# Kernel optimization log

Hardware: AMD Instinct MI355X
Metric: run time of the kernel (lower is better)

## Reference

```python
"""Two layers of a chunk-causal hybrid encoder trunk with parallel head groups.

Each layer: h = RMSNorm_pre(x); one combined input projection whose columns are
partitioned among three token mixers (gMLP spatial gating, RetNet retention,
FoX forgetting attention); each branch output is multiplied by a SiLU gate of
the branch width; branch outputs are concatenated over head groups and passed
through one output projection; the post-RMSNorm of that is added to x.

Inputs:
  x            (BATCH, SEQ, D_MODEL)
  pre_gain     (DEPTH, D_MODEL)
  post_gain    (DEPTH, D_MODEL)
  w_in         (DEPTH, D_MODEL, D_IN)
  b_forget     (DEPTH, F_HEADS)
  a_norm_gain  (DEPTH, A_GROUPS, HEAD_DIM)
  a_spatial_w  (DEPTH, A_GROUPS, A_BLOCK, A_BLOCK)
  a_spatial_b  (DEPTH, A_GROUPS, A_BLOCK)
  w_out        (DEPTH, D_MIX, D_MODEL)
Output: (BATCH, SEQ, D_MODEL)
"""
import jax, jax.numpy as jnp
from jax import lax

D_MODEL = 1024
BATCH = 8
SEQ = 4096
DEPTH = 2

CHUNK = 64
HEAD_DIM = 64
D_MIX = D_MODEL
A_WIDTH = D_MIX // 4
R_WIDTH = 3 * D_MIX // 8
F_WIDTH = 3 * D_MIX // 8
A_GROUPS = A_WIDTH // HEAD_DIM
R_HEADS = R_WIDTH // HEAD_DIM
F_HEADS = F_WIDTH // HEAD_DIM
A_BLOCK = 128
Q_BLOCK = 128
ROPE_THETA = 10000.0
EPS = 1e-6

A_COLS = 3 * A_WIDTH
R_COLS = 4 * R_WIDTH
F_COLS = 4 * F_WIDTH + F_HEADS
D_IN = A_COLS + R_COLS + F_COLS


def _rms_norm(x, gain):
    xf = x.astype(jnp.float32)
    y = xf * lax.rsqrt(jnp.mean(xf * xf, axis=-1, keepdims=True) + EPS)
    return (y * gain.astype(jnp.float32)).astype(x.dtype)


def _layer_norm(x, gain=None):
    xf = x.astype(jnp.float32)
    mu = jnp.mean(xf, axis=-1, keepdims=True)
    var = jnp.mean(jnp.square(xf - mu), axis=-1, keepdims=True)
    y = (xf - mu) * lax.rsqrt(var + EPS)
    if gain is not None:
        y = y * gain.astype(jnp.float32)
    return y.astype(x.dtype)


def _rope(x):
    s, d = x.shape[1], x.shape[3]
    half = d // 2
    inv = ROPE_THETA ** (-jnp.arange(half, dtype=jnp.float32) / half)
    ang = jnp.arange(s, dtype=jnp.float32)[:, None] * inv[None, :]
    cos = jnp.cos(ang)[:, None, :].astype(x.dtype)
    sin = jnp.sin(ang)[:, None, :].astype(x.dtype)
    x1, x2 = x[..., :half], x[..., half:]
    return jnp.concatenate([x1 * cos - x2 * sin, x1 * sin + x2 * cos], axis=-1)


def _spatial_gating(u, v, ln_gain, w_s, b_s):
    b, s, _ = v.shape
    v = _layer_norm(v.reshape(b, s, A_GROUPS, HEAD_DIM), ln_gain)
    v = v.reshape(b, s // A_BLOCK, A_BLOCK, A_GROUPS, HEAD_DIM)
    pos = jnp.arange(A_BLOCK)
    allowed = (pos[None, :] // CHUNK) <= (pos[:, None] // CHUNK)
    w = jnp.where(allowed[None], w_s, jnp.zeros_like(w_s))
    mixed = jnp.einsum('gij,bnjgc->bnigc', w, v) + b_s.T[:, :, None]
    return u * mixed.reshape(b, s, A_WIDTH)


def _retention(q, k, v):
    b, s, h, d = q.shape
    nc = s // CHUNK
    dt = v.dtype
    q = _rope(q) * (d ** -0.5)
    k = _rope(k)
    log_gamma = jnp.log(1.0 - jnp.exp2(-5.0 - jnp.arange(h, dtype=jnp.float32)))
    pos = jnp.arange(CHUNK, dtype=jnp.float32)
    dist = jnp.abs(pos[:, None] - pos[None, :])
    intra_decay = jnp.exp(log_gamma[:, None, None] * dist).astype(dt)
    k_decay = jnp.exp(log_gamma[None, :] * (CHUNK - 1 - pos)[:, None]).astype(dt)
    q_decay = jnp.exp(log_gamma[None, :] * (pos + 1.0)[:, None]).astype(dt)
    chunk_decay = jnp.exp(log_gamma * CHUNK).astype(dt)
    qc = q.reshape(b, nc, CHUNK, h, d)
    kc = k.reshape(b, nc, CHUNK, h, d)
    vc = v.reshape(b, nc, CHUNK, h, d)
    scores = jnp.einsum('bnihd,bnjhd->bnhij', qc, kc) * intra_decay
    intra = jnp.einsum('bnhij,bnjhe->bnihe', scores, vc)
    kv = jnp.einsum('bnjhd,bnjhe->nbhde', kc * k_decay[:, :, None], vc)

    def step(state, kv_c):
        return state * chunk_decay[:, None, None] + kv_c, state

    _, s_prev = lax.scan(step, jnp.zeros((b, h, d, d), dt), kv)
    cross = jnp.einsum('bnihd,nbhde->bnihe', qc * q_decay[:, :, None], s_prev)
    out = (intra + cross).reshape(b, s, h, d)
    return _layer_norm(out)


def _forgetting_attention(q, k, v, f_logit):
    b, s, h, d = q.shape
    scale = d ** -0.5
    cum_f = jnp.cumsum(jax.nn.log_sigmoid(f_logit.astype(jnp.float32)), axis=1)
    cum_f = jnp.transpose(cum_f, (0, 2, 1))
    outs = []
    for i in range(s // Q_BLOCK):
        q0, q1 = i * Q_BLOCK, (i + 1) * Q_BLOCK
        qb = q[:, q0:q1]
        kb = k[:, :q1]
        vb = v[:, :q1]
        logits = jnp.einsum('bqhd,bkhd->bhqk', qb, kb).astype(jnp.float32) * scale
        logits = logits + cum_f[:, :, q0:q1, None] - cum_f[:, :, None, :q1]
        qpos = q0 + jnp.arange(Q_BLOCK)
        kpos = jnp.arange(q1)
        causal = kpos[None, :] <= qpos[:, None]
        logits = jnp.where(causal, logits, -jnp.inf)
        p = jax.nn.softmax(logits, axis=-1).astype(v.dtype)
        outs.append(jnp.einsum('bhqk,bkhd->bqhd', p, vb))
    return jnp.concatenate(outs, axis=1)


def _hybrid_layer(x, pre_g, post_g, w_in, b_f, a_ln_g, a_ws, a_bs, w_out):
    b, s, _ = x.shape
    h = _rms_norm(x, pre_g)
    z = jnp.einsum('bsd,de->bse', h, w_in)
    a_z, r_z, f_z = jnp.split(z, [A_COLS, A_COLS + R_COLS], axis=-1)

    a_u, a_v, a_g = jnp.split(a_z, 3, axis=-1)
    a_out = _spatial_gating(jax.nn.gelu(a_u), jax.nn.gelu(a_v), a_ln_g, a_ws, a_bs) * jax.nn.silu(a_g)

    r_q, r_k, r_v, r_g = jnp.split(r_z, 4, axis=-1)
    hs = (b, s, R_HEADS, HEAD_DIM)
    r_out = _retention(r_q.reshape(hs), r_k.reshape(hs), r_v.reshape(hs)).reshape(b, s, R_WIDTH)
    r_out = r_out * jax.nn.silu(r_g)

    f_q, f_k, f_v, f_g, f_lg = jnp.split(
        f_z, [F_WIDTH, 2 * F_WIDTH, 3 * F_WIDTH, 4 * F_WIDTH], axis=-1)
    hs = (b, s, F_HEADS, HEAD_DIM)
    f_out = _forgetting_attention(f_q.reshape(hs), f_k.reshape(hs), f_v.reshape(hs), f_lg + b_f)
    f_out = f_out.reshape(b, s, F_WIDTH) * jax.nn.silu(f_g)

    y = jnp.concatenate([a_out, r_out, f_out], axis=-1)
    o = jnp.einsum('bse,ed->bsd', y, w_out)
    return x + _rms_norm(o, post_g)


def setup_inputs(seed: int = 0) -> dict:
    key = jax.random.key(seed)
    ks = jax.random.split(key, 9)
    f32 = jnp.float32
    x = jax.random.normal(ks[0], (BATCH, SEQ, D_MODEL), f32)
    pre_gain = 1.0 + 0.02 * jax.random.normal(ks[1], (DEPTH, D_MODEL), f32)
    post_gain = 1.0 + 0.02 * jax.random.normal(ks[2], (DEPTH, D_MODEL), f32)
    w_in = jax.random.normal(ks[3], (DEPTH, D_MODEL, D_IN), f32) * (D_MODEL ** -0.5)
    b_forget = 3.0 + 0.5 * jax.random.normal(ks[4], (DEPTH, F_HEADS), f32)
    a_norm_gain = 1.0 + 0.02 * jax.random.normal(ks[5], (DEPTH, A_GROUPS, HEAD_DIM), f32)
    a_spatial_w = jax.random.normal(ks[6], (DEPTH, A_GROUPS, A_BLOCK, A_BLOCK), f32) * (A_BLOCK ** -0.5)
    a_spatial_b = 1.0 + 0.02 * jax.random.normal(ks[7], (DEPTH, A_GROUPS, A_BLOCK), f32)
    w_out = jax.random.normal(ks[8], (DEPTH, D_MIX, D_MODEL), f32) * (D_MIX ** -0.5)
    return {"x": x, "pre_gain": pre_gain, "post_gain": post_gain, "w_in": w_in,
            "b_forget": b_forget, "a_norm_gain": a_norm_gain, "a_spatial_w": a_spatial_w,
            "a_spatial_b": a_spatial_b, "w_out": w_out}


def reference(x, pre_gain, post_gain, w_in, b_forget, a_norm_gain, a_spatial_w, a_spatial_b, w_out):
    for l in range(DEPTH):
        x = _hybrid_layer(x, pre_gain[l], post_gain[l], w_in[l], b_forget[l],
                          a_norm_gain[l], a_spatial_w[l], a_spatial_b[l], w_out[l])
    return x
```

## Files before the change

### kernel.hip

```cpp
#include <hip/hip_runtime.h>
#include <hip/hip_cooperative_groups.h>
#include <cstdint>
#include <cstdio>
namespace cg = cooperative_groups;

#ifndef PROBE_PH
#define PROBE_PH -1
#endif
#ifndef MEGA
#define MEGA 1
#endif

#define DI __device__ __forceinline__
typedef unsigned short bf16_t;
typedef short bf16x8 __attribute__((ext_vector_type(8)));
typedef short s16x4 __attribute__((ext_vector_type(4)));
typedef float f32x4 __attribute__((ext_vector_type(4)));
typedef float f32x16 __attribute__((ext_vector_type(16)));

constexpr int NB = 8, SEQ = 4096, DM = 1024, NTOK = NB * SEQ, DIN = 3846, ZLD = 3072, NPAD = 3968;
constexpr int NTHREADS = 256;
constexpr float EPS = 1e-6f;
constexpr float LOG2E = 1.4426950408889634f;
constexpr float SKIP_T = 40.f;
constexpr int C_AU = 0, C_AV = 256, C_AG = 512, C_RQ = 768, C_RK = 1152, C_RG = 1536, C_FQ = 1920, C_FK = 2304, C_FG = 2688;
constexpr int LDS_MAIN = 2 * 2 * 128 * 72 * 2;
constexpr int LDS_BYTES = LDS_MAIN + 64;

struct Params {
    const float *x, *pre_g, *post_g, *w_in, *b_f, *a_ng, *a_sw, *a_sb, *w_out;
    float* out;
    bf16_t *WinT, *WoutT, *WsA, *hb, *z, *y, *vTf, *vTr, *x1b;
    bf16_t* o;
    float *kv, *lf, *cf, *rope, *kn;
    unsigned* ctr;
    unsigned* bar;
    int never;
    int pad0;
};

constexpr size_t WS_CTR = 0;
constexpr size_t WS_BAR = 256;
constexpr size_t WS_WINT = 256 + 16384;
constexpr size_t WS_WOUTT = WS_WINT + (size_t)2 * NPAD * 1024 * 2;
constexpr size_t WS_WSA = WS_WOUTT + (size_t)2 * 1024 * 1024 * 2;
constexpr size_t WS_ROPE = WS_WSA + (size_t)2 * 4 * 128 * 128 * 2;
constexpr size_t WS_LF = WS_ROPE + (size_t)4096 * 32 * 2 * 4;
constexpr size_t WS_CF = WS_LF + (size_t)48 * 4096 * 4;
constexpr size_t WS_VTF = WS_CF + (size_t)48 * 4096 * 4;
constexpr size_t WS_VTR = WS_VTF + (size_t)48 * 64 * 4096 * 2;
constexpr size_t WS_HB = WS_VTR + (size_t)48 * 64 * 4096 * 2;
constexpr size_t WS_Y = WS_HB + (size_t)NTOK * 1024 * 2;
constexpr size_t WS_KV = WS_Y + (size_t)NTOK * 1024 * 2;
constexpr size_t WS_Z = WS_KV + (size_t)3072 * 4096 * 4;
constexpr size_t WS_X1B = WS_Z + (size_t)NTOK * ZLD * 2;
constexpr size_t WS_KN = WS_X1B + (size_t)NTOK * 1024 * 2;
constexpr size_t WS_END = WS_KN + 16384;

DI int ltid() { int t = threadIdx.x; asm volatile("" : "+v"(t)); return t; }
DI float bf2f(unsigned v) { return __uint_as_float(v << 16); }
typedef __bf16 bf16v2_t __attribute__((ext_vector_type(2)));
typedef float f32x2_t __attribute__((ext_vector_type(2)));
DI unsigned pk2(float lo, float hi) { const f32x2_t v = {lo, hi}; return __builtin_bit_cast(unsigned, __builtin_convertvector(v, bf16v2_t)); }
DI bf16_t f2bf(float x) { return (bf16_t)(pk2(x, 0.f) & 0xffffu); }
DI float lo_f(unsigned w) { return __uint_as_float(w << 16); }
DI float hi_f(unsigned w) { return __uint_as_float(w & 0xffff0000u); }
DI int crow(int reg, int h) { return (reg & 3) + 8 * (reg >> 2) + 4 * h; }
#define IDX4(jj) ((lane + 64 * ((jj) >> 1)) * 2 + ((jj) & 1))
DI float wave_sum(float v) {
#pragma unroll
    for (int o = 1; o < 64; o <<= 1) v += __shfl_xor(v, o);
    return v;
// ... 62 lines not shown
            const unsigned tg = og / nx;
            if (og + 1u == (tg + 1u) * nx) xb_add(&bar[XB_TOPGEN], 1u);
            else XB_SPIN(xb_ld(&bar[XB_TOPGEN]) == tg, bar);
            __builtin_amdgcn_fence(__ATOMIC_ACQUIRE, "agent");
            xb_add(&bar[XB_XGEN(b.x)], 1u);
            asm volatile("s_waitcnt vmcnt(0)" ::: "memory");
        } else {
            XB_SPIN(xb_ld(&bar[XB_XGEN(b.x)]) == gen, bar);
            __builtin_amdgcn_fence(__ATOMIC_ACQUIRE, "agent");
            asm volatile("s_waitcnt vmcnt(0)" ::: "memory");
        }
    }
    __syncthreads();
}

DI void transpose_item(const float* __restrict__ W, int N, int NP, bf16_t* __restrict__ WT, int item, float* scr) {
    const int tid = ltid();
    const int nblk = NP / 64, kb = item / nblk, nb = item % nblk, k0 = kb * 64, n0 = nb * 64;
#pragma unroll
    for (int i = 0; i < 16; ++i) {
        const int kk = i * 4 + (tid >> 6), nn = tid & 63;
        scr[kk * 65 + nn] = (n0 + nn < N) ? W[(size_t)(k0 + kk) * N + n0 + nn] : 0.f;
    }
    __syncthreads();
    const int n = tid >> 2, c = tid & 3;
    uint4 o0, o1;
    const float* s = scr + (c * 16) * 65 + n;
    o0.x = pk2(s[0 * 65], s[1 * 65]); o0.y = pk2(s[2 * 65], s[3 * 65]); o0.z = pk2(s[4 * 65], s[5 * 65]); o0.w = pk2(s[6 * 65], s[7 * 65]);
    o1.x = pk2(s[8 * 65], s[9 * 65]); o1.y = pk2(s[10 * 65], s[11 * 65]); o1.z = pk2(s[12 * 65], s[13 * 65]); o1.w = pk2(s[14 * 65], s[15 * 65]);
    uint4* dst = (uint4*)(WT + (size_t)(n0 + n) * 1024 + k0 + c * 16);
    dst[0] = o0; dst[1] = o1;
    __syncthreads();
}

DI void rms_row_to_bf16(const float* xrow, const float* gain, bf16_t* orow, int lane) {
    f32x4 v[4]; float ss = 0.f;
#pragma unroll
    for (int j = 0; j < 4; ++j) { v[j] = ((const f32x4*)xrow)[lane + 64 * j]; ss += (v[j].x * v[j].x + v[j].y * v[j].y) + (v[j].z * v[j].z + v[j].w * v[j].w); }
    const float rstd = rsqrtf(wave_sum(ss) * (1.f / 1024.f) + EPS);
#pragma unroll
    for (int j = 0; j < 4; ++j) {
        const f32x4 g = ((const f32x4*)gain)[lane + 64 * j];
        uint2 w; w.x = pk2(v[j].x * rstd * g.x, v[j].y * rstd * g.y); w.y = pk2(v[j].z * rstd * g.z, v[j].w * rstd * g.w);
        ((uint2*)orow)[lane + 64 * j] = w;
    }
}

constexpr int I_IN = 16 * (NPAD / 64), I_OUT = 16 * 16;
DI void wt_item(const Params& p, int l, int it, float* scr) {
    if (it < I_IN) transpose_item(p.w_in + (size_t)l * 1024 * DIN, DIN, NPAD, p.WinT + (size_t)l * NPAD * 1024, it, scr);
    else transpose_item(p.w_out + (size_t)l * 1024 * 1024, 1024, 1024, p.WoutT + (size_t)l * 1024 * 1024, it - I_IN, scr);
}
DI void phase0(const Params& p, char* smem) {
    const int tid = ltid(), G = gridDim.x;
    if (blockIdx.x == 0 && tid < 8) p.ctr[tid] = 0u;
    float* scr = (float*)smem;
    for (int it = blockIdx.x; it < I_IN + I_OUT; it += G) wt_item(p, 0, it, scr);
    const int gt = blockIdx.x * NTHREADS + tid, GT = G * NTHREADS;
    for (int idx = gt; idx < 2 * 4 * 128 * 128; idx += GT) {
        const int i = (idx >> 7) & 127, j = idx & 127;
        const float w = p.a_sw[idx];
        p.WsA[idx] = f2bf(((j >> 6) <= (i >> 6)) ? w : 0.f);
    }
    for (int idx = gt; idx < 4096 * 32; idx += GT) {
        const int pos = idx >> 5, i = idx & 31;
// ... 19 lines not shown
        for (int q = 0; q < 2; ++q) {
            const float rstd = rsqrtf(ss[q] * (1.f / 1024.f) + EPS);
#pragma unroll
            for (int j = 0; j < 2; ++j) {
                const f32x4 ga = ((const f32x4*)p.pre_g)[IDX4(2 * j)], gb = ((const f32x4*)p.pre_g)[IDX4(2 * j + 1)], va = v[q][2 * j], vb = v[q][2 * j + 1];
                uint4 w2; w2.x = pk2(va.x * rstd * ga.x, va.y * rstd * ga.y); w2.y = pk2(va.z * rstd * ga.z, va.w * rstd * ga.w);
                w2.z = pk2(vb.x * rstd * gb.x, vb.y * rstd * gb.y); w2.w = pk2(vb.z * rstd * gb.z, vb.w * rstd * gb.w);
                ((uint4*)(p.hb + (size_t)(row + q) * 1024))[lane + 64 * j] = w2;
            }
        }
    }
}

template <int MODE>
DI void gemm_phase(const Params& p, int layer, char* smem) {
    const bf16_t* __restrict__ A = MODE == 0 ? p.hb : p.y;
    const bf16_t* __restrict__ Bt = MODE == 0 ? p.WinT + (size_t)layer * NPAD * 1024 : p.WoutT + (size_t)layer * 1024 * 1024;
    constexpr int NTN = MODE == 0 ? 30 : 8, K = 1024, NKT = K / 64;
    const int ntiles = 256 * NTN;
    bf16_t* As = (bf16_t*)smem;
    bf16_t* Bs = As + 2 * 128 * 72;
    const int tid = ltid(), w = tid >> 6, lane = tid & 63, r = lane & 31, h = lane >> 5, wm = w >> 1, wn = w & 1;
    const bool xmap = (gridDim.x & 7) == 0;
    const int xcd = blockIdx.x & 7, nper = gridDim.x >> 3;
    const int tstart = xmap ? (int)(blockIdx.x >> 3) : (int)blockIdx.x, tend = xmap ? 32 * NTN : ntiles, tstep = xmap ? nper : (int)gridDim.x;
#define TILE_MN(t_, m0_, n0_, nt_) { const int grp_ = (t_) / (8 * NTN), rr_ = (t_) % (8 * NTN); nt_ = rr_ >> 3; m0_ = ((xmap ? xcd * 32 : 0) + grp_ * 8 + (rr_ & 7)) * 128; n0_ = nt_ * 128; }
    int goff[4];
#pragma unroll
    for (int i = 0; i < 4; ++i) { const int R = w * 32 + i * 8 + (lane >> 3); goff[i] = R * K + (((lane & 7) ^ ((R >> 1) & 7)) * 8); }
    LAS unsigned char* lds = (LAS unsigned char*)smem;
#define DMA_SLAB(pa, pb, koff, bufi) { _Pragma("unroll") for (int i_ = 0; i_ < 4; ++i_) { \
// ... 2 lines not shown
    const bf16_t *ga = A, *gb = Bt;
    if (tstart < tend) {
        int m0f, n0f, ntf;
        TILE_MN(tstart, m0f, n0f, ntf)
        ga = A + (size_t)m0f * K; gb = Bt + (size_t)n0f * K;
        DMA_SLAB(ga, gb, 0, 0)
    }
    asm volatile("s_waitcnt vmcnt(0)" ::: "memory");
    __syncthreads();
    const int l15 = lane & 15, q4 = lane >> 4, fsw = (l15 >> 1) & 7;
    for (int t = tstart; t < tend; t += tstep) {
        int m0, n0, nt;
        TILE_MN(t, m0, n0, nt)
        const bf16_t *gan = ga, *gbn = gb;
        if (t + tstep < tend) { int m0n, n0n, ntn; TILE_MN(t + tstep, m0n, n0n, ntn) gan = A + (size_t)m0n * K; gbn = Bt + (size_t)n0n * K; }
        f32x4 acc[4][4];
#pragma unroll
        for (int a = 0; a < 4; ++a)
#pragma unroll
            for (int b = 0; b < 4; ++b) acc[a][b] = (f32x4){0.f, 0.f, 0.f, 0.f};
#pragma unroll
        for (int kt = 0; kt < NKT; ++kt) {
            const int buf = kt & 1;
            if (kt + 1 < NKT) { DMA_SLAB(ga, gb, (kt + 1) * 64, buf ^ 1) } else { DMA_SLAB(gan, gbn, 0, buf ^ 1) }
            const char* as = smem + buf * 32768 + (wm * 64 + l15) * 128;
            const char* bs = smem + buf * 32768 + 16384 + (wn * 64 + l15) * 128;
#pragma unroll
            for (int kk = 0; kk < 2; ++kk) {
                const int co = ((4 * kk + q4) ^ fsw) * 16;
                bf16x8 fn[4], fm[4];
#pragma unroll
                for (int t4 = 0; t4 < 4; ++t4) { fn[t4] = *(const bf16x8*)(bs + t4 * 16 * 128 + co); fm[t4] = *(const bf16x8*)(as + t4 * 16 * 128 + co); }
#pragma unroll
                for (int tn = 0; tn < 4; ++tn)
#pragma unroll
                    for (int tm = 0; tm < 4; ++tm) acc[tn][tm] = MFMA16(fn[tn], fm[tm], acc[tn][tm]);
            }
            asm volatile("s_waitcnt vmcnt(0)" ::: "memory");
            __syncthreads();
        }
        ga = gan; gb = gbn;
// ... 18 lines not shown
                if (wn == 0 && q4 < 2) {
#pragma unroll
                    for (int tm = 0; tm < 4; ++tm) {
                        const int tok = m0 + wm * 64 + tm * 16 + l15, b = tok >> 12, sq = tok & 4095;
#pragma unroll
                        for (int u = 0; u < 4; ++u) {
                            const int n = 4 * q4 + u;
                            if (n < 6) p.lf[(size_t)(b * 6 + n) * 4096 + sq] = logsigmoid_f(acc[0][tm][u] + p.b_f[layer * 6 + n]);
                        }
                    }
                }
            } else {
                int kind;
                if (nt < 4) kind = 1; else if (nt < 6) kind = 2; else if (nt < 9) kind = 3; else if (nt < 12) kind = 4; else if (nt < 15) kind = 0;
                else if (nt < 18) kind = 2; else if (nt < 21) kind = 5; else if (nt < 27) kind = 0; else kind = 2;
                if (nt >= 21 && nt < 24) {
                    float mxn = 0.f;
#pragma unroll
                    for (int tm = 0; tm < 4; ++tm) {
                        float ssq = 0.f;
#pragma unroll
                        for (int tn = 0; tn < 4; ++tn)
#pragma unroll
                            for (int i = 0; i < 4; ++i) ssq += acc[tn][tm][i] * acc[tn][tm][i];
                        ssq += __shfl_xor(ssq, 16); ssq += __shfl_xor(ssq, 32);
                        mxn = fmaxf(mxn, ssq);
                    }
#pragma unroll
                    for (int o = 1; o < 16; o <<= 1) mxn = fmaxf(mxn, __shfl_xor(mxn, o));
                    if (lane == 0) p.kn[((m0 >> 12) * 6 + (nt - 21) * 2 + wn) * 64 + (((m0 & 4095) + wm * 64) >> 6)] = sqrtf(mxn);
// ... 18 lines not shown
                        }
                    }
#pragma unroll
                    for (int tn = 0; tn < 4; ++tn) {
                        if (kind == 1) {
#pragma unroll
                            for (int i = 0; i < 4; ++i) acc[tn][tm][i] = gelu_tanh_f(acc[tn][tm][i]);
                        } else if (kind == 2) {
#pragma unroll
                            for (int i = 0; i < 4; ++i) acc[tn][tm][i] = silu_f(acc[tn][tm][i]);
                        } else if (kind == 5) {
#pragma unroll
                            for (int i = 0; i < 4; ++i) acc[tn][tm][i] *= 0.125f * LOG2E;
                        }
                        uint2 v; v.x = pk2(acc[tn][tm][0], acc[tn][tm][1]); v.y = pk2(acc[tn][tm][2], acc[tn][tm][3]);
                        *(uint2*)(Cs + (wm * 64 + tm * 16 + l15) * 136 + wn * 64 + tn * 16 + 4 * q4) = v;
                    }
                    __builtin_amdgcn_sched_barrier(0);
                }
                __syncthreads();
                if ((nt >= 12 && nt < 15) || (nt >= 24 && nt < 27)) {
                    const int n = tid >> 1, mh = tid & 1;
                    const int hd = (nt >= 24 ? nt - 24 : nt - 12) * 2 + (n >> 6), e = n & 63, bb = m0 >> 12, s0 = (m0 & 4095) + mh * 64;
                    bf16_t* dst = (nt >= 24 ? p.vTf : p.vTr) + ((size_t)(bb * 6 + hd) * 64 + e) * 4096 + s0;
                    const bf16_t* src = Cs + (mh * 64) * 136 + n;
#pragma unroll
                    for (int g8 = 0; g8 < 8; ++g8) {
                        uint4 o;
                        o.x = (unsigned)src[(g8 * 8 + 0) * 136] | ((unsigned)src[(g8 * 8 + 1) * 136] << 16);
                        o.y = (unsigned)src[(g8 * 8 + 2) * 136] | ((unsigned)src[(g8 * 8 + 3) * 136] << 16);
                        o.z = (unsigned)src[(g8 * 8 + 4) * 136] | ((unsigned)src[(g8 * 8 + 5) * 136] << 16);
                        o.w = (unsigned)src[(g8 * 8 + 6) * 136] | ((unsigned)src[(g8 * 8 + 7) * 136] << 16);
                        *(uint4*)(dst + g8 * 8) = o;
                    }
                } else {
                    const int n0z = n0 - (nt >= 27 ? 768 : (nt >= 15 ? 384 : 0));
#pragma unroll
                    for (int i = 0; i < 8; ++i) {
                        const int c = tid + i * 256, row = c >> 4, cc = c & 15;
                        *(uint4*)(p.z + (size_t)(m0 + row) * ZLD + n0z + cc * 8) = *(const uint4*)&Cs[row * 136 + cc * 8];
                    }
                }
                __syncthreads();
            }
        }
    }
    if (MODE == 0) {
        const bf16_t* gbl = Bt + (size_t)3840 * K;
// ... 18 lines not shown
                for (int kk = 0; kk < 2; ++kk) {
                    const int co = ((4 * kk + q4) ^ fsw) * 16;
                    const bf16x8 fnl = *(const bf16x8*)(bs + co);
                    const bf16x8 fm0 = *(const bf16x8*)(as + co), fm1 = *(const bf16x8*)(as + 16 * 128 + co);
                    lacc[0] = MFMA16(fnl, fm0, lacc[0]); lacc[1] = MFMA16(fnl, fm1, lacc[1]);
                }
            }
            __syncthreads();
            if (q4 < 2) {
#pragma unroll
                for (int tm = 0; tm < 2; ++tm) {
                    const int tok = m0 + w * 32 + tm * 16 + l15, b = tok >> 12, sq = tok & 4095;
#pragma unroll
                    for (int u = 0; u < 4; ++u) {
                        const int n = 4 * q4 + u;
                        if (n < 6) p.lf[(size_t)(b * 6 + n) * 4096 + sq] = logsigmoid_f(lacc[tm][u] + p.b_f[layer * 6 + n]);
                    }
                }
            }
        }
    }
}

DI void unpack8(const uint4 v, float* f) { f[0] = lo_f(v.x); f[1] = hi_f(v.x); f[2] = lo_f(v.y); f[3] = hi_f(v.y); f[4] = lo_f(v.z); f[5] = hi_f(v.z); f[6] = lo_f(v.w); f[7] = hi_f(v.w); }

DI void abranch_item(const Params& p, int layer, int item, char* smem) {
    const int g = item & 3, nb = (item >> 2) & 31, b = item >> 7;
    const int t0 = b * 4096 + nb * 128;
    bf16_t* vnT = (bf16_t*)smem;
    const int tid = ltid(), w = tid >> 6, lane = tid & 63, r = lane & 31, h = lane >> 5;
    {
// ... 128 lines not shown
    for (int q = 0; q < 16; ++q) st[q] = 0.f;
    const float* kvb = p.kv + (size_t)bh * 64 * 4096 + e_own * 64 + dpart * 16;
#pragma unroll 8
    for (int m = 0; m < seg * 8; ++m) {
        const f32x4* s4 = (const f32x4*)(kvb + (size_t)m * 4096);
#pragma unroll
        for (int i = 0; i < 4; ++i) { const f32x4 t = s4[i]; st[4 * i] = st[4 * i] * cd + t.x; st[4 * i + 1] = st[4 * i + 1] * cd + t.y; st[4 * i + 2] = st[4 * i + 2] * cd + t.z; st[4 * i + 3] = st[4 * i + 3] * cd + t.w; }
    }
    const int lj = tid >> 2, lpart = tid & 3;
    const bf16_t* zr0 = p.z + (size_t)(b * 4096 + seg * 512 + lj) * ZLD + hd * 64 + lpart * 16;
    const bf16_t* vs0 = p.vTr + ((size_t)bh * 64 + lj) * 4096 + seg * 512 + lpart * 16;
    const float* kvs = kvb + (size_t)(seg * 8) * 4096;
    uint4 pq0 = *(const uint4*)(zr0 + C_RQ), pq1 = *(const uint4*)(zr0 + C_RQ + 8), pk0 = *(const uint4*)(zr0 + C_RK), pk1 = *(const uint4*)(zr0 + C_RK + 8);
    uint4 pv0 = *(const uint4*)vs0, pv1 = *(const uint4*)(vs0 + 8);
    f32x4 pkv0 = ((const f32x4*)kvs)[0], pkv1 = ((const f32x4*)kvs)[1], pkv2 = ((const f32x4*)kvs)[2], pkv3 = ((const f32x4*)kvs)[3];
    for (int c = 0; c < 8; ++c) {
        const int n = seg * 8 + c, t0 = b * 4096 + n * 64;
        uint2 sgr[4];
        {
            uint4 s0, s1;
            s0.x = pk2(st[0], st[1]); s0.y = pk2(st[2], st[3]); s0.z = pk2(st[4], st[5]); s0.w = pk2(st[6], st[7]);
            s1.x = pk2(st[8], st[9]); s1.y = pk2(st[10], st[11]); s1.z = pk2(st[12], st[13]); s1.w = pk2(st[14], st[15]);
            *(uint4*)&ST[e_own * 72 + dpart * 16] = s0; *(uint4*)&ST[e_own * 72 + dpart * 16 + 8] = s1;
            const int j = lj, part = lpart;
            const uint4 q0 = pq0, q1 = pq1, k0 = pk0, k1 = pk1, v0 = pv0, v1 = pv1;
            *(uint4*)&Qs[j * 72 + part * 16] = q0; *(uint4*)&Qs[j * 72 + part * 16 + 8] = q1;
            *(uint4*)&Ks[j * 72 + part * 16] = k0; *(uint4*)&Ks[j * 72 + part * 16 + 8] = k1;
            const float qd = expf(lg * (float)(j + 1));
            float qf[16]; unpack8(q0, qf); unpack8(q1, qf + 8);
            uint4 d0, d1;
            d0.x = pk2(qf[0] * qd, qf[1] * qd); d0.y = pk2(qf[2] * qd, qf[3] * qd); d0.z = pk2(qf[4] * qd, qf[5] * qd); d0.w = pk2(qf[6] * qd, qf[7] * qd);
            d1.x = pk2(qf[8] * qd, qf[9] * qd); d1.y = pk2(qf[10] * qd, qf[11] * qd); d1.z = pk2(qf[12] * qd, qf[13] * qd); d1.w = pk2(qf[14] * qd, qf[15] * qd);
            *(uint4*)&Qds[j * 72 + part * 16] = d0; *(uint4*)&Qds[j * 72 + part * 16 + 8] = d1;
            *(uint4*)&VT[j * 72 + part * 16] = v0; *(uint4*)&VT[j * 72 + part * 16 + 8] = v1;
            if (c + 1 < 8) {
                const bf16_t* zr = zr0 + (size_t)(c + 1) * 64 * ZLD;
                pq0 = *(const uint4*)(zr + C_RQ); pq1 = *(const uint4*)(zr + C_RQ + 8); pk0 = *(const uint4*)(zr + C_RK); pk1 = *(const uint4*)(zr + C_RK + 8);
                pv0 = *(const uint4*)(vs0 + (c + 1) * 64); pv1 = *(const uint4*)(vs0 + (c + 1) * 64 + 8);
            }
            {
                const int i_ = (w & 1) * 32 + r, et_ = w >> 1;
                const bf16_t* gsrc = p.z + (size_t)(t0 + i_) * ZLD + C_RG + hd * 64 + et_ * 32 + 4 * h;
#pragma unroll
// ... 5 lines not shown
        {
            const int it = w & 1, jt = w >> 1;
            f32x16 acc = zero16();
#pragma unroll
            for (int ks = 0; ks < 4; ++ks) {
                const bf16x8 a = *(const bf16x8*)&Ks[(jt * 32 + r) * 72 + ks * 16 + h * 8];
                const bf16x8 bb = *(const bf16x8*)&Qs[(it * 32 + r) * 72 + ks * 16 + h * 8];
                acc = MFMA32(a, bb, acc);
            }
            const int i = it * 32 + r;
#pragma unroll
            for (int gq = 0; gq < 4; ++gq) {
                const int j0 = jt * 32 + 8 * gq + 4 * h;
                float pv[4];
#pragma unroll
                for (int u = 0; u < 4; ++u) { const int dd = i - (j0 + u); pv[u] = acc[4 * gq + u] * expf(lg * (float)(dd < 0 ? -dd : dd)); }
                uint2 o; o.x = pk2(pv[0], pv[1]); o.y = pk2(pv[2], pv[3]);
                *(uint2*)&Ps[i * 72 + j0] = o;
            }
        }
        __syncthreads();
        const int it = w & 1, et = w >> 1;
        f32x16 acc = zero16();
#pragma unroll
        for (int ks = 0; ks < 4; ++ks) {
            const bf16x8 a = *(const bf16x8*)&VT[(et * 32 + r) * 72 + ks * 16 + h * 8];
            const bf16x8 bb = *(const bf16x8*)&Ps[(it * 32 + r) * 72 + ks * 16 + h * 8];
            acc = MFMA32(a, bb, acc);
        }
#pragma unroll
        for (int ks = 0; ks < 4; ++ks) {
// ... 19 lines not shown
                const int e0 = et * 32 + 8 * gq + 4 * h;
                const uint2 sg = sgr[gq];
                uint2 o;
                o.x = pk2((acc[4 * gq] - mean) * rstd * lo_f(sg.x), (acc[4 * gq + 1] - mean) * rstd * hi_f(sg.x));
                o.y = pk2((acc[4 * gq + 2] - mean) * rstd * lo_f(sg.y), (acc[4 * gq + 3] - mean) * rstd * hi_f(sg.y));
                *(uint2*)(p.y + (size_t)tok * 1024 + 256 + hd * 64 + e0) = o;
            }
        }
        {
            const f32x4 kq[4] = {pkv0, pkv1, pkv2, pkv3};
#pragma unroll
            for (int i2 = 0; i2 < 4; ++i2) { const f32x4 t = kq[i2]; st[4 * i2] = st[4 * i2] * cd + t.x; st[4 * i2 + 1] = st[4 * i2 + 1] * cd + t.y; st[4 * i2 + 2] = st[4 * i2 + 2] * cd + t.z; st[4 * i2 + 3] = st[4 * i2 + 3] * cd + t.w; }
            if (c + 1 < 8) { const f32x4* s4 = (const f32x4*)(kvs + (size_t)(c + 1) * 4096); pkv0 = s4[0]; pkv1 = s4[1]; pkv2 = s4[2]; pkv3 = s4[3]; }
            __builtin_amdgcn_sched_barrier(0);
        }
        __syncthreads();
    }
}

DI void attn_item(const Params& p, int item, char* smem) {
    const int qb = 15 - item / 48, bh = item % 48, hd = bh % 6, b = bh / 6;
    float* Fall = (float*)smem;
    LAS unsigned char* lds = (LAS unsigned char*)smem;
    const int tid = ltid(), w = tid >> 6, lane = tid & 63, r = lane & 31, h = lane >> 5;
    const int q0w = qb * 256 + w * 64;
    const float* cfb = p.cf + (size_t)bh * 4096;
    const int nkt = 4 * qb + 4;
    const bf16_t* kbase = p.z + (size_t)b * 4096 * ZLD + C_FK + hd * 64;
    const bf16_t* vbase = p.vTf + (size_t)bh * 64 * 4096;
#define ATT_DMA(kt_, s_) { const int ln_ = ltid() & 63; _Pragma("unroll") for (int i_ = 0; i_ < 2; ++i_) { \
        const int R_ = (w * 2 + i_) * 8 + (ln_ >> 3), c_ = ((ln_ & 7) ^ ((R_ >> 1) & 7)) * 8;     \
        __builtin_amdgcn_global_load_lds((const unsigned*)(kbase + (size_t)(kt_) * 64 * ZLD + R_ * ZLD + c_), (LAS unsigned*)(lds + 16384 + (s_) * 16384 + (w * 2 + i_) * 1024), 16, 0, 0); \
// ... 147 lines not shown
        __syncthreads();
        const int it = *s_item;
        __syncthreads();
        if (it >= N_RET + N_ATT + N_A + n_w) break;
        if (it < N_RET) ret_item(p, it, smem);
        else if (it < N_RET + N_ATT) attn_item(p, it - N_RET, smem);
        else if (it < N_RET + N_ATT + N_A) abranch_item(p, layer, it - N_RET - N_ATT, smem);
        else wt_item(p, 1, it - N_RET - N_ATT - N_A, (float*)smem);
        __syncthreads();
    }
}

DI void phase4(const Params& p, int layer, char* smem) {
    const int tid = ltid(), wv = tid >> 6, lane = tid & 63;
    const f32x4* pg = (const f32x4*)(p.post_g + layer * 1024);
    const f32x4* g2 = (const f32x4*)(p.pre_g + 1024);
    for (int row = (blockIdx.x * 4 + wv) * 2; row < NTOK; row += gridDim.x * 8) {
        f32x4 v[2][4], xv[2][4]; float ss[2] = {0.f, 0.f};
#pragma unroll
        for (int q = 0; q < 2; ++q)
#pragma unroll
            for (int j = 0; j < 2; ++j) { const uint4 ow = ((const uint4*)(p.o + (size_t)(row + q) * 1024))[lane + 64 * j]; v[q][2 * j] = (f32x4){lo_f(ow.x), hi_f(ow.x), lo_f(ow.y), hi_f(ow.y)}; v[q][2 * j + 1] = (f32x4){lo_f(ow.z), hi_f(ow.z), lo_f(ow.w), hi_f(ow.w)};
                if (layer == 0) { xv[q][2 * j] = ((const f32x4*)(p.x + (size_t)(row + q) * 1024))[IDX4(2 * j)]; xv[q][2 * j + 1] = ((const f32x4*)(p.x + (size_t)(row + q) * 1024))[IDX4(2 * j + 1)]; }
                else { const uint4 xw = ((const uint4*)(p.x1b + (size_t)(row + q) * 1024))[lane + 64 * j]; xv[q][2 * j] = (f32x4){lo_f(xw.x), hi_f(xw.x), lo_f(xw.y), hi_f(xw.y)}; xv[q][2 * j + 1] = (f32x4){lo_f(xw.z), hi_f(xw.z), lo_f(xw.w), hi_f(xw.w)}; } }
#pragma unroll
        for (int q = 0; q < 2; ++q)
#pragma unroll
            for (int j = 0; j < 4; ++j) ss[q] += (v[q][j].x * v[q][j].x + v[q][j].y * v[q][j].y) + (v[q][j].z * v[q][j].z + v[q][j].w * v[q][j].w);
#pragma unroll
        for (int o = 1; o < 64; o <<= 1) { ss[0] += __shfl_xor(ss[0], o); ss[1] += __shfl_xor(ss[1], o); }
        float s2[2] = {0.f, 0.f};
// ... 1 lines not shown
        for (int q = 0; q < 2; ++q) {
            const float rstd = rsqrtf(ss[q] * (1.f / 1024.f) + EPS);
#pragma unroll
            for (int j = 0; j < 4; ++j) {
                const f32x4 g = pg[IDX4(j)];
                v[q][j] = xv[q][j] + v[q][j] * rstd * g;
                if (layer != 0) ((f32x4*)(p.out + (size_t)(row + q) * 1024))[IDX4(j)] = v[q][j];
                s2[q] += (v[q][j].x * v[q][j].x + v[q][j].y * v[q][j].y) + (v[q][j].z * v[q][j].z + v[q][j].w * v[q][j].w);
            }
        }
        if (layer == 0) {
#pragma unroll
            for (int o = 1; o < 64; o <<= 1) { s2[0] += __shfl_xor(s2[0], o); s2[1] += __shfl_xor(s2[1], o); }
#pragma unroll
            for (int q = 0; q < 2; ++q) {
                const float rstd2 = rsqrtf(s2[q] * (1.f / 1024.f) + EPS);
#pragma unroll
                for (int j = 0; j < 2; ++j) {
                    const f32x4 ga = g2[IDX4(2 * j)], gb = g2[IDX4(2 * j + 1)], va = v[q][2 * j], vb = v[q][2 * j + 1];
                    uint4 wv2; wv2.x = pk2(va.x * rstd2 * ga.x, va.y * rstd2 * ga.y); wv2.y = pk2(va.z * rstd2 * ga.z, va.w * rstd2 * ga.w);
                    wv2.z = pk2(vb.x * rstd2 * gb.x, vb.y * rstd2 * gb.y); wv2.w = pk2(vb.z * rstd2 * gb.z, vb.w * rstd2 * gb.w);
                    ((uint4*)(p.hb + (size_t)(row + q) * 1024))[lane + 64 * j] = wv2;
                    uint4 xw; xw.x = pk2(va.x, va.y); xw.y = pk2(va.z, va.w); xw.z = pk2(vb.x, vb.y); xw.w = pk2(vb.z, vb.w);
                    ((uint4*)(p.x1b + (size_t)(row + q) * 1024))[lane + 64 * j] = xw;
                }
            }
        }
    }
}

template <int PH>
__global__ void __launch_bounds__(NTHREADS, 2) __attribute__((amdgpu_waves_per_eu(2, 2))) k_phase(Params p, int layer) {
    extern __shared__ __attribute__((aligned(16))) char smem[];
    if (PH == 0) phase0(p, smem);
    else if (PH == 1) gemm_phase<0>(p, layer, smem);
    else if (PH == 2) phase2a(p, layer, smem);
    else if (PH == 3) phase2b(p, layer, smem, layer);
// ... 58 lines not shown
        if (per_cu > 2) per_cu = 2;
        grid_blocks = cus * per_cu;
    }
    if (grid_blocks < 0) return;
    Params p{};
    p.x = (const float*)d_in[0]; p.pre_g = (const float*)d_in[1]; p.post_g = (const float*)d_in[2]; p.w_in = (const float*)d_in[3];
    p.b_f = (const float*)d_in[4]; p.a_ng = (const float*)d_in[5]; p.a_sw = (const float*)d_in[6]; p.a_sb = (const float*)d_in[7]; p.w_out = (const float*)d_in[8];
    p.out = (float*)d_out;
    char* ws = (char*)d_ws;
    p.ctr = (unsigned*)(ws + WS_CTR);
    p.bar = (unsigned*)(ws + WS_BAR);
    p.WinT = (bf16_t*)(ws + WS_WINT); p.WoutT = (bf16_t*)(ws + WS_WOUTT); p.WsA = (bf16_t*)(ws + WS_WSA);
    p.rope = (float*)(ws + WS_ROPE); p.lf = (float*)(ws + WS_LF); p.cf = (float*)(ws + WS_CF);
    p.vTf = (bf16_t*)(ws + WS_VTF); p.vTr = (bf16_t*)(ws + WS_VTR);
    p.hb = (bf16_t*)(ws + WS_HB); p.y = (bf16_t*)(ws + WS_Y); p.kv = (float*)(ws + WS_KV);
    p.z = (bf16_t*)(ws + WS_Z); p.kn = (float*)(ws + WS_KN); p.x1b = (bf16_t*)(ws + WS_X1B); p.o = (bf16_t*)(ws + WS_HB);
#if MEGA
    hipMemsetAsync(ws + WS_BAR, 0, XCD_BAR_WORDS * 4, stream);
    void* args[] = {&p};
    hipError_t e = hipLaunchCooperativeKernel((void*)k_mega, dim3(grid_blocks), dim3(NTHREADS), args, LDS_BYTES, stream);
    if (e != hipSuccess) fprintf(stderr, "cooperative launch failed: %s (grid %d)\n", hipGetErrorString(e), grid_blocks);
#else
    const dim3 g(grid_blocks), bl(NTHREADS);
    hipLaunchKernelGGL(k_phase<0>, g, bl, LDS_BYTES, stream, p, 0);
    for (int layer = 0; layer < 2; ++layer) {
        hipLaunchKernelGGL(k_phase<1>, g, bl, LDS_BYTES, stream, p, layer);
        hipLaunchKernelGGL(k_phase<2>, g, bl, LDS_BYTES, stream, p, layer);
        hipLaunchKernelGGL(k_phase<3>, g, bl, LDS_BYTES, stream, p, layer);
        hipLaunchKernelGGL(k_phase<4>, g, bl, LDS_BYTES, stream, p, layer);
        hipLaunchKernelGGL(k_phase<5>, g, bl, LDS_BYTES, stream, p, layer);
    }
// ... 3 lines not shown
```

Before: 1.398 ms.

## Fold layer-1 pre-RMSNorm into input GEMM and transpose V in-tile

For layer 1, the pre-norm gain is folded into the transposed w_in weights. The per-row rstd is stored as a float array and applied to the GEMM accumulator epilogue, so the input GEMM reads x1b directly and phase4 no longer writes a normalized hb copy. For V tiles, the GEMM swaps the A/B LDS operands so the output lands pre-transposed in LDS, which turns the strided scalar gather into 16-byte vector copies. Retention decay factors are also precomputed once per thread instead of calling expf each chunk, and a per-chunk __syncthreads is moved outside the loop. The last change carries a risk of a LDS race.

```diff
diff --git a/kernel.hip b/kernel.hip
--- a/kernel.hip
+++ b/kernel.hip
@@ -32,7 +32,7 @@
     float* out;
     bf16_t *WinT, *WoutT, *WsA, *hb, *z, *y, *vTf, *vTr, *x1b;
     bf16_t* o;
-    float *kv, *lf, *cf, *rope, *kn;
+    float *kv, *lf, *cf, *rope, *kn, *rs;
     unsigned* ctr;
     unsigned* bar;
     int never;
@@ -55,7 +55,8 @@
 constexpr size_t WS_Z = WS_KV + (size_t)3072 * 4096 * 4;
 constexpr size_t WS_X1B = WS_Z + (size_t)NTOK * ZLD * 2;
 constexpr size_t WS_KN = WS_X1B + (size_t)NTOK * 1024 * 2;
-constexpr size_t WS_END = WS_KN + 16384;
+constexpr size_t WS_RS = WS_KN + 16384;
+constexpr size_t WS_END = WS_RS + (size_t)NTOK * 4;
 
 DI int ltid() { int t = threadIdx.x; asm volatile("" : "+v"(t)); return t; }
 DI float bf2f(unsigned v) { return __uint_as_float(v << 16); }
@@ -148,13 +149,13 @@
     __syncthreads();
 }
 
-DI void transpose_item(const float* __restrict__ W, int N, int NP, bf16_t* __restrict__ WT, int item, float* scr) {
+DI void transpose_item(const float* __restrict__ W, int N, int NP, bf16_t* __restrict__ WT, int item, float* scr, const float* __restrict__ gain = nullptr) {
     const int tid = ltid();
     const int nblk = NP / 64, kb = item / nblk, nb = item % nblk, k0 = kb * 64, n0 = nb * 64;
 #pragma unroll
     for (int i = 0; i < 16; ++i) {
         const int kk = i * 4 + (tid >> 6), nn = tid & 63;
-        scr[kk * 65 + nn] = (n0 + nn < N) ? W[(size_t)(k0 + kk) * N + n0 + nn] : 0.f;
+        scr[kk * 65 + nn] = (n0 + nn < N) ? W[(size_t)(k0 + kk) * N + n0 + nn] * (gain ? gain[k0 + kk] : 1.f) : 0.f;
     }
     __syncthreads();
     const int n = tid >> 2, c = tid & 3;
@@ -182,7 +183,7 @@
 
 constexpr int I_IN = 16 * (NPAD / 64), I_OUT = 16 * 16;
 DI void wt_item(const Params& p, int l, int it, float* scr) {
-    if (it < I_IN) transpose_item(p.w_in + (size_t)l * 1024 * DIN, DIN, NPAD, p.WinT + (size_t)l * NPAD * 1024, it, scr);
+    if (it < I_IN) transpose_item(p.w_in + (size_t)l * 1024 * DIN, DIN, NPAD, p.WinT + (size_t)l * NPAD * 1024, it, scr, l == 1 ? p.pre_g + 1024 : nullptr);
     else transpose_item(p.w_out + (size_t)l * 1024 * 1024, 1024, 1024, p.WoutT + (size_t)l * 1024 * 1024, it - I_IN, scr);
 }
 DI void phase0(const Params& p, char* smem) {
@@ -232,7 +233,8 @@
 
 template <int MODE>
 DI void gemm_phase(const Params& p, int layer, char* smem) {
-    const bf16_t* __restrict__ A = MODE == 0 ? p.hb : p.y;
+    const bf16_t* __restrict__ A = MODE == 0 ? (layer == 0 ? p.hb : p.x1b) : p.y;
+    const float* __restrict__ rsp = (MODE == 0 && layer != 0) ? p.rs : nullptr;
     const bf16_t* __restrict__ Bt = MODE == 0 ? p.WinT + (size_t)layer * NPAD * 1024 : p.WoutT + (size_t)layer * 1024 * 1024;
     constexpr int NTN = MODE == 0 ? 30 : 8, K = 1024, NKT = K / 64;
     const int ntiles = 256 * NTN;
@@ -265,6 +267,9 @@
         TILE_MN(t, m0, n0, nt)
         const bf16_t *gan = ga, *gbn = gb;
         if (t + tstep < tend) { int m0n, n0n, ntn; TILE_MN(t + tstep, m0n, n0n, ntn) gan = A + (size_t)m0n * K; gbn = Bt + (size_t)n0n * K; }
+        const bool isv = MODE == 0 && ((nt >= 12 && nt < 15) || (nt >= 24 && nt < 27));
+        const int offm = isv ? 16384 + (wn * 64 + l15) * 128 : (wm * 64 + l15) * 128;
+        const int offn = isv ? (wm * 64 + l15) * 128 : 16384 + (wn * 64 + l15) * 128;
         f32x4 acc[4][4];
 #pragma unroll
         for (int a = 0; a < 4; ++a)
@@ -274,8 +279,8 @@
         for (int kt = 0; kt < NKT; ++kt) {
             const int buf = kt & 1;
             if (kt + 1 < NKT) { DMA_SLAB(ga, gb, (kt + 1) * 64, buf ^ 1) } else { DMA_SLAB(gan, gbn, 0, buf ^ 1) }
-            const char* as = smem + buf * 32768 + (wm * 64 + l15) * 128;
-            const char* bs = smem + buf * 32768 + 16384 + (wn * 64 + l15) * 128;
+            const char* as = smem + buf * 32768 + offm;
+            const char* bs = smem + buf * 32768 + offn;
 #pragma unroll
             for (int kk = 0; kk < 2; ++kk) {
                 const int co = ((4 * kk + q4) ^ fsw) * 16;
@@ -324,6 +329,23 @@
                 int kind;
                 if (nt < 4) kind = 1; else if (nt < 6) kind = 2; else if (nt < 9) kind = 3; else if (nt < 12) kind = 4; else if (nt < 15) kind = 0;
                 else if (nt < 18) kind = 2; else if (nt < 21) kind = 5; else if (nt < 27) kind = 0; else kind = 2;
+                if (rsp) {
+                    if (isv) {
+#pragma unroll
+                        for (int a2 = 0; a2 < 4; ++a2) {
+                            const f32x4 rv = *(const f32x4*)(rsp + m0 + wm * 64 + a2 * 16 + 4 * q4);
+#pragma unroll
+                            for (int b2 = 0; b2 < 4; ++b2) acc[a2][b2] = acc[a2][b2] * rv;
+                        }
+                    } else {
+#pragma unroll
+                        for (int tm = 0; tm < 4; ++tm) {
+                            const float rv = rsp[m0 + wm * 64 + tm * 16 + l15];
+#pragma unroll
+                            for (int tn = 0; tn < 4; ++tn) acc[tn][tm] = acc[tn][tm] * rv;
+                        }
+                    }
+                }
                 if (nt >= 21 && nt < 24) {
                     float mxn = 0.f;
 #pragma unroll
@@ -372,24 +394,20 @@
                             for (int i = 0; i < 4; ++i) acc[tn][tm][i] *= 0.125f * LOG2E;
                         }
                         uint2 v; v.x = pk2(acc[tn][tm][0], acc[tn][tm][1]); v.y = pk2(acc[tn][tm][2], acc[tn][tm][3]);
-                        *(uint2*)(Cs + (wm * 64 + tm * 16 + l15) * 136 + wn * 64 + tn * 16 + 4 * q4) = v;
+                        if (isv) *(uint2*)(Cs + (wn * 64 + tm * 16 + l15) * 136 + wm * 64 + tn * 16 + 4 * q4) = v;
+                        else *(uint2*)(Cs + (wm * 64 + tm * 16 + l15) * 136 + wn * 64 + tn * 16 + 4 * q4) = v;
                     }
                     __builtin_amdgcn_sched_barrier(0);
                 }
                 __syncthreads();
-                if ((nt >= 12 && nt < 15) || (nt >= 24 && nt < 27)) {
-                    const int n = tid >> 1, mh = tid & 1;
-                    const int hd = (nt >= 24 ? nt - 24 : nt - 12) * 2 + (n >> 6), e = n & 63, bb = m0 >> 12, s0 = (m0 & 4095) + mh * 64;
-                    bf16_t* dst = (nt >= 24 ? p.vTf : p.vTr) + ((size_t)(bb * 6 + hd) * 64 + e) * 4096 + s0;
-                    const bf16_t* src = Cs + (mh * 64) * 136 + n;
-#pragma unroll
-                    for (int g8 = 0; g8 < 8; ++g8) {
-                        uint4 o;
-                        o.x = (unsigned)src[(g8 * 8 + 0) * 136] | ((unsigned)src[(g8 * 8 + 1) * 136] << 16);
-                        o.y = (unsigned)src[(g8 * 8 + 2) * 136] | ((unsigned)src[(g8 * 8 + 3) * 136] << 16);
-                        o.z = (unsigned)src[(g8 * 8 + 4) * 136] | ((unsigned)src[(g8 * 8 + 5) * 136] << 16);
-                        o.w = (unsigned)src[(g8 * 8 + 6) * 136] | ((unsigned)src[(g8 * 8 + 7) * 136] << 16);
-                        *(uint4*)(dst + g8 * 8) = o;
+                if (isv) {
+                    const int te = ltid();
+#pragma unroll
+                    for (int i = 0; i < 8; ++i) {
+                        const int c = te + i * 256, n = c >> 4, cc = c & 15;
+                        const int hd = (nt >= 24 ? nt - 24 : nt - 12) * 2 + (n >> 6), e = n & 63;
+                        bf16_t* dst = (nt >= 24 ? p.vTf : p.vTr) + ((size_t)((m0 >> 12) * 6 + hd) * 64 + e) * 4096 + (m0 & 4095) + cc * 8;
+                        *(uint4*)dst = *(const uint4*)&Cs[n * 136 + cc * 8];
                     }
                 } else {
                     const int n0z = n0 - (nt >= 27 ? 768 : (nt >= 15 ? 384 : 0));
@@ -438,7 +456,7 @@
 #pragma unroll
                     for (int u = 0; u < 4; ++u) {
                         const int n = 4 * q4 + u;
-                        if (n < 6) p.lf[(size_t)(b * 6 + n) * 4096 + sq] = logsigmoid_f(lacc[tm][u] + p.b_f[layer * 6 + n]);
+                        if (n < 6) p.lf[(size_t)(b * 6 + n) * 4096 + sq] = logsigmoid_f(lacc[tm][u] * (rsp ? rsp[tok] : 1.f) + p.b_f[layer * 6 + n]);
                     }
                 }
             }
@@ -597,6 +615,13 @@
     uint4 pq0 = *(const uint4*)(zr0 + C_RQ), pq1 = *(const uint4*)(zr0 + C_RQ + 8), pk0 = *(const uint4*)(zr0 + C_RK), pk1 = *(const uint4*)(zr0 + C_RK + 8);
     uint4 pv0 = *(const uint4*)vs0, pv1 = *(const uint4*)(vs0 + 8);
     f32x4 pkv0 = ((const f32x4*)kvs)[0], pkv1 = ((const f32x4*)kvs)[1], pkv2 = ((const f32x4*)kvs)[2], pkv3 = ((const f32x4*)kvs)[3];
+    const float qd_c = expf(lg * (float)(lj + 1));
+    float dec[16];
+    {
+        const int i_ = (w & 1) * 32 + r, jt_ = w >> 1;
+#pragma unroll
+        for (int q = 0; q < 16; ++q) { const int dd = i_ - (jt_ * 32 + crow(q, h)); dec[q] = expf(lg * (float)(dd < 0 ? -dd : dd)); }
+    }
     for (int c = 0; c < 8; ++c) {
         const int n = seg * 8 + c, t0 = b * 4096 + n * 64;
         uint2 sgr[4];
@@ -609,7 +634,7 @@
             const uint4 q0 = pq0, q1 = pq1, k0 = pk0, k1 = pk1, v0 = pv0, v1 = pv1;
             *(uint4*)&Qs[j * 72 + part * 16] = q0; *(uint4*)&Qs[j * 72 + part * 16 + 8] = q1;
             *(uint4*)&Ks[j * 72 + part * 16] = k0; *(uint4*)&Ks[j * 72 + part * 16 + 8] = k1;
-            const float qd = expf(lg * (float)(j + 1));
+            const float qd = qd_c;
             float qf[16]; unpack8(q0, qf); unpack8(q1, qf + 8);
             uint4 d0, d1;
             d0.x = pk2(qf[0] * qd, qf[1] * qd); d0.y = pk2(qf[2] * qd, qf[3] * qd); d0.z = pk2(qf[4] * qd, qf[5] * qd); d0.w = pk2(qf[6] * qd, qf[7] * qd);
@@ -645,7 +670,7 @@
                 const int j0 = jt * 32 + 8 * gq + 4 * h;
                 float pv[4];
 #pragma unroll
-                for (int u = 0; u < 4; ++u) { const int dd = i - (j0 + u); pv[u] = acc[4 * gq + u] * expf(lg * (float)(dd < 0 ? -dd : dd)); }
+                for (int u = 0; u < 4; ++u) pv[u] = acc[4 * gq + u] * dec[4 * gq + u];
                 uint2 o; o.x = pk2(pv[0], pv[1]); o.y = pk2(pv[2], pv[3]);
                 *(uint2*)&Ps[i * 72 + j0] = o;
             }
@@ -695,8 +720,8 @@
             if (c + 1 < 8) { const f32x4* s4 = (const f32x4*)(kvs + (size_t)(c + 1) * 4096); pkv0 = s4[0]; pkv1 = s4[1]; pkv2 = s4[2]; pkv3 = s4[3]; }
             __builtin_amdgcn_sched_barrier(0);
         }
-        __syncthreads();
-    }
+    }
+    __syncthreads();
 }
 
 DI void attn_item(const Params& p, int item, char* smem) {
@@ -874,7 +899,6 @@
 DI void phase4(const Params& p, int layer, char* smem) {
     const int tid = ltid(), wv = tid >> 6, lane = tid & 63;
     const f32x4* pg = (const f32x4*)(p.post_g + layer * 1024);
-    const f32x4* g2 = (const f32x4*)(p.pre_g + 1024);
     for (int row = (blockIdx.x * 4 + wv) * 2; row < NTOK; row += gridDim.x * 8) {
         f32x4 v[2][4], xv[2][4]; float ss[2] = {0.f, 0.f};
 #pragma unroll
@@ -906,13 +930,10 @@
             for (int o = 1; o < 64; o <<= 1) { s2[0] += __shfl_xor(s2[0], o); s2[1] += __shfl_xor(s2[1], o); }
 #pragma unroll
             for (int q = 0; q < 2; ++q) {
-                const float rstd2 = rsqrtf(s2[q] * (1.f / 1024.f) + EPS);
+                if (lane == 0) p.rs[row + q] = rsqrtf(s2[q] * (1.f / 1024.f) + EPS);
 #pragma unroll
                 for (int j = 0; j < 2; ++j) {
-                    const f32x4 ga = g2[IDX4(2 * j)], gb = g2[IDX4(2 * j + 1)], va = v[q][2 * j], vb = v[q][2 * j + 1];
-                    uint4 wv2; wv2.x = pk2(va.x * rstd2 * ga.x, va.y * rstd2 * ga.y); wv2.y = pk2(va.z * rstd2 * ga.z, va.w * rstd2 * ga.w);
-                    wv2.z = pk2(vb.x * rstd2 * gb.x, vb.y * rstd2 * gb.y); wv2.w = pk2(vb.z * rstd2 * gb.z, vb.w * rstd2 * gb.w);
-                    ((uint4*)(p.hb + (size_t)(row + q) * 1024))[lane + 64 * j] = wv2;
+                    const f32x4 va = v[q][2 * j], vb = v[q][2 * j + 1];
                     uint4 xw; xw.x = pk2(va.x, va.y); xw.y = pk2(va.z, va.w); xw.z = pk2(vb.x, vb.y); xw.w = pk2(vb.z, vb.w);
                     ((uint4*)(p.x1b + (size_t)(row + q) * 1024))[lane + 64 * j] = xw;
                 }
@@ -1001,7 +1022,7 @@
     p.rope = (float*)(ws + WS_ROPE); p.lf = (float*)(ws + WS_LF); p.cf = (float*)(ws + WS_CF);
     p.vTf = (bf16_t*)(ws + WS_VTF); p.vTr = (bf16_t*)(ws + WS_VTR);
     p.hb = (bf16_t*)(ws + WS_HB); p.y = (bf16_t*)(ws + WS_Y); p.kv = (float*)(ws + WS_KV);
-    p.z = (bf16_t*)(ws + WS_Z); p.kn = (float*)(ws + WS_KN); p.x1b = (bf16_t*)(ws + WS_X1B); p.o = (bf16_t*)(ws + WS_HB);
+    p.z = (bf16_t*)(ws + WS_Z); p.kn = (float*)(ws + WS_KN); p.rs = (float*)(ws + WS_RS); p.x1b = (bf16_t*)(ws + WS_X1B); p.o = (bf16_t*)(ws + WS_HB);
 #if MEGA
     hipMemsetAsync(ws + WS_BAR, 0, XCD_BAR_WORDS * 4, stream);
     void* args[] = {&p};
```

Result: no change. 1.391 ms (-0.5%).
